# Kernel tuning notes

Measured on AMD Instinct MI355X. Metric: run time of the kernel, lower is better.

The kernel has to match this reference:

```python
"""One layer of a conditioned hybrid streaming-encoder trunk.

Inputs:  x (BATCH, SEQ, D_MODEL) float32 residual stream, c (BATCH, D_MODEL) float32
per-sequence conditioning vector, plus learned parameters.
Output:  (BATCH, SEQ, D_MODEL).

Layer = DeepNorm post-norm residual with adaLN shift/scale/gate from c:
  h  = LN(x) * (1 + scale1) + shift1
  y  = W_out( sig(gA) * Wa(FoX(h)) + sig(gB) * Wb(RWKV7(h)) )   (Griffin-style gated merge)
  x1 = LN1(alpha * x  + gate1 * y)
  h2 = LN(x1) * (1 + scale2) + shift2
  x2 = LN2(alpha * x1 + gate2 * SwiGLU(h2))
FoX heads and RWKV-7 heads take their columns from ONE combined input projection
(together with the two merge-gate logits). Both mixers are causal per frame, which
satisfies the chunk-causal constraint.
"""
import jax, jax.numpy as jnp
from jax import lax

D_MODEL = 2048
BATCH = 4
SEQ = 2048
DEPTH = 1

CHUNK = 64
Q_BLOCK = 128
FOX_HEADS = 8
FOX_HEAD_DIM = 128
FOX_WIDTH = FOX_HEADS * FOX_HEAD_DIM
RWKV_HEAD_DIM = 64
RWKV_HEADS = 16
RWKV_WIDTH = RWKV_HEADS * RWKV_HEAD_DIM
DECAY_LORA = 96
AAA_LORA = 96
GATE_LORA = 256
RWKV_LNX_EPS = 64e-5
D_FF = ((8 * D_MODEL // 3 + 255) // 256) * 256
DEEPNORM_ALPHA = (2.0 * DEPTH) ** 0.25
DEEPNORM_BETA = (8.0 * DEPTH) ** -0.25
LN_EPS = 1e-5
RMS_EPS = 1e-6
FOX_COLS = 4 * FOX_WIDTH + FOX_HEADS
RWKV_COLS = 3 * RWKV_WIDTH + DECAY_LORA + AAA_LORA + GATE_LORA
IN_COLS = FOX_COLS + RWKV_COLS + 2 * D_MODEL


def _layernorm(x):
    xf = x.astype(jnp.float32)
    mu = jnp.mean(xf, axis=-1, keepdims=True)
    var = jnp.mean(jnp.square(xf - mu), axis=-1, keepdims=True)
    return ((xf - mu) * lax.rsqrt(var + LN_EPS)).astype(x.dtype)


def _rmsnorm(x, g):
    xf = x.astype(jnp.float32)
    y = xf * lax.rsqrt(jnp.mean(jnp.square(xf), axis=-1, keepdims=True) + RMS_EPS)
    return y.astype(x.dtype) * g


def _forgetting_attention(q, k, v, log_f):
    """q,k,v: (B,H,S,Dh); log_f: (B,H,S) float32 log forget gates.
    logit[t,s] = q_t.k_s/sqrt(Dh) + sum_{s<j<=t} log f_j, per-frame causal."""
    s_len = q.shape[2]
    cum = jnp.cumsum(log_f, axis=-1)
    scale = FOX_HEAD_DIM ** -0.5
    outs = []
    for blk in range(s_len // Q_BLOCK):
        q0, q1 = blk * Q_BLOCK, (blk + 1) * Q_BLOCK
        qb = q[:, :, q0:q1]
        kb, vb = k[:, :, :q1], v[:, :, :q1]
        logits = jnp.einsum('bhqd,bhkd->bhqk', qb, kb).astype(jnp.float32) * scale
        logits = logits + cum[:, :, q0:q1, None] - cum[:, :, None, :q1]
        qpos = jnp.arange(q0, q1)[:, None]
        kpos = jnp.arange(q1)[None, :]
        logits = jnp.where(kpos <= qpos, logits, -jnp.inf)
        p = jax.nn.softmax(logits, axis=-1)
        outs.append(jnp.einsum('bhqk,bhkd->bhqd', p.astype(vb.dtype), vb))
    return jnp.concatenate(outs, axis=2)


def _rwkv7_recurrence(r, w, k, v, a, b):
    """Generalised delta-rule state update (RWKV-7), all inputs (B,S,H,N) float32.
    S_t = S_{t-1} (diag(w_t) + a_t^T b_t) + v_t^T k_t ;  y_t = S_t r_t."""
    bsz, _, heads, n = r.shape

    def step(state, inp):
        r_t, w_t, k_t, v_t, a_t, b_t = inp
        sa = jnp.einsum('bhvk,bhk->bhv', state, a_t)
        state = (state * w_t[:, :, None, :]
                 + sa[..., None] * b_t[:, :, None, :]
                 + v_t[..., None] * k_t[:, :, None, :])
        y = jnp.einsum('bhvk,bhk->bhv', state, r_t)
        return state, y

    xs = tuple(jnp.moveaxis(t, 1, 0) for t in (r, w, k, v, a, b))
    s0 = jnp.zeros((bsz, heads, n, n), jnp.float32)
    _, ys = lax.scan(step, s0, xs)
    return jnp.moveaxis(ys, 0, 1)


def setup_inputs(seed: int = 0) -> dict:
    key = jax.random.key(seed)
    ks = jax.random.split(key, 32)
    f32 = jnp.float32
    nrm = lambda i, shape, s: (jax.random.normal(ks[i], shape, f32) * s).astype(f32)
    D = D_MODEL
    return {
        "x": nrm(0, (BATCH, SEQ, D), 1.0),
        "c": nrm(1, (BATCH, D), 1.0),
        "w_ada": nrm(2, (D, 6 * D), 0.5 * D ** -0.5),
        "b_ada": nrm(3, (6 * D,), 0.01),
        "w_in": nrm(4, (D, IN_COLS), D ** -0.5),
        "b_fgate": 2.0 + nrm(5, (FOX_HEADS,), 0.5),
        "q_norm_g": 1.0 + nrm(6, (FOX_HEAD_DIM,), 0.02),
        "k_norm_g": 1.0 + nrm(7, (FOX_HEAD_DIM,), 0.02),
        "rwkv_mu": jax.random.uniform(ks[8], (RWKV_COLS,), f32, 0.1, 0.9),
        "rwkv_w0": nrm(9, (RWKV_WIDTH,), 0.5),
        "rwkv_w2": nrm(10, (DECAY_LORA, RWKV_WIDTH), 0.5 * DECAY_LORA ** -0.5),
        "rwkv_a0": nrm(11, (RWKV_WIDTH,), 0.1),
        "rwkv_a2": nrm(12, (AAA_LORA, RWKV_WIDTH), AAA_LORA ** -0.5),
        "rwkv_g2": nrm(13, (GATE_LORA, RWKV_WIDTH), GATE_LORA ** -0.5),
        "rwkv_k_k": 0.85 + nrm(14, (RWKV_WIDTH,), 0.02),
        "rwkv_k_a": 1.0 + nrm(15, (RWKV_WIDTH,), 0.02),
        "rwkv_r_k": nrm(16, (RWKV_HEADS, RWKV_HEAD_DIM), 0.1),
        "rwkv_lnx_g": 1.0 + nrm(17, (RWKV_WIDTH,), 0.02),
        "rwkv_lnx_b": nrm(18, (RWKV_WIDTH,), 0.01),
        "w_branch_a": nrm(19, (FOX_WIDTH, D), DEEPNORM_BETA * FOX_WIDTH ** -0.5),
        "w_branch_b": nrm(20, (RWKV_WIDTH, D), DEEPNORM_BETA * RWKV_WIDTH ** -0.5),
        "w_out": nrm(21, (D, D), DEEPNORM_BETA * D ** -0.5),
        "ln1_g": 1.0 + nrm(22, (D,), 0.02),
        "ln1_b": nrm(23, (D,), 0.01),
        "w_ffn_gu": nrm(24, (D, 2 * D_FF), D ** -0.5),
        "w_ffn_down": nrm(25, (D_FF, D), DEEPNORM_BETA * D_FF ** -0.5),
        "ln2_g": 1.0 + nrm(26, (D,), 0.02),
        "ln2_b": nrm(27, (D,), 0.01),
    }


def reference(x, c, w_ada, b_ada, w_in, b_fgate, q_norm_g, k_norm_g,
              rwkv_mu, rwkv_w0, rwkv_w2, rwkv_a0, rwkv_a2, rwkv_g2,
              rwkv_k_k, rwkv_k_a, rwkv_r_k, rwkv_lnx_g, rwkv_lnx_b,
              w_branch_a, w_branch_b, w_out, ln1_g, ln1_b,
              w_ffn_gu, w_ffn_down, ln2_g, ln2_b):
    assert x.shape[1] % CHUNK == 0
    B, S, _ = x.shape
    f32 = jnp.float32

    mod = jnp.einsum('bd,de->be', jax.nn.silu(c), w_ada) + b_ada
    shift1, scale1, gate1, shift2, scale2, gate2 = jnp.split(mod[:, None, :], 6, axis=-1)

    for _layer in range(DEPTH):
        h = _layernorm(x) * (1.0 + scale1) + shift1
        proj = jnp.einsum('bsd,de->bse', h, w_in)
        fox = proj[..., :FOX_COLS]
        rw = proj[..., FOX_COLS:FOX_COLS + RWKV_COLS]
        gate_a, gate_b = jnp.split(proj[..., FOX_COLS + RWKV_COLS:], 2, axis=-1)

        fq, fk, fv, f_og, f_logit = jnp.split(
            fox, [FOX_WIDTH, 2 * FOX_WIDTH, 3 * FOX_WIDTH, 4 * FOX_WIDTH], axis=-1)
        q = _rmsnorm(fq.reshape(B, S, FOX_HEADS, FOX_HEAD_DIM), q_norm_g)
        k = _rmsnorm(fk.reshape(B, S, FOX_HEADS, FOX_HEAD_DIM), k_norm_g)
        v = fv.reshape(B, S, FOX_HEADS, FOX_HEAD_DIM)
        log_f = jax.nn.log_sigmoid((f_logit + b_fgate).astype(f32))
        o = _forgetting_attention(q.transpose(0, 2, 1, 3), k.transpose(0, 2, 1, 3),
                                  v.transpose(0, 2, 1, 3), log_f.transpose(0, 2, 1))
        o = o.transpose(0, 2, 1, 3).reshape(B, S, FOX_WIDTH) * jax.nn.sigmoid(f_og)
        u_a = jnp.einsum('bse,ed->bsd', o, w_branch_a)

        rw_prev = jnp.pad(rw, ((0, 0), (1, 0), (0, 0)))[:, :-1]
        rw = rw + (rw_prev - rw) * rwkv_mu
        r, kr, vr, xw, xa, xg = jnp.split(
            rw, [RWKV_WIDTH, 2 * RWKV_WIDTH, 3 * RWKV_WIDTH, 3 * RWKV_WIDTH + DECAY_LORA,
                 3 * RWKV_WIDTH + DECAY_LORA + AAA_LORA], axis=-1)
        w_raw = -jax.nn.softplus(-(rwkv_w0 + jnp.tanh(xw) @ rwkv_w2)) - 0.5
        w = jnp.exp(-jnp.exp(w_raw.astype(f32)))
        a = jax.nn.sigmoid(rwkv_a0 + xa @ rwkv_a2)
        g = jax.nn.sigmoid(xg) @ rwkv_g2
        hs = lambda t: t.reshape(B, S, RWKV_HEADS, RWKV_HEAD_DIM).astype(f32)
        kk = hs(kr * rwkv_k_k)
        kk = kk / jnp.maximum(jnp.linalg.norm(kk, axis=-1, keepdims=True), 1e-12)
        kr = kr * (1.0 + (a - 1.0) * rwkv_k_a)
        rh, kh, vh, ah = hs(r), hs(kr), hs(vr), hs(a)
        y = _rwkv7_recurrence(rh, hs(w), kh, vh, -kk, kk * ah)
        mu_y = jnp.mean(y, axis=-1, keepdims=True)
        var_y = jnp.mean(jnp.square(y - mu_y), axis=-1, keepdims=True)
        y = (y - mu_y) * lax.rsqrt(var_y + RWKV_LNX_EPS)
        y = y.reshape(B, S, RWKV_WIDTH) * rwkv_lnx_g + rwkv_lnx_b
        bonus = jnp.sum(rh * kh * rwkv_r_k, axis=-1, keepdims=True) * vh
        y = (y + bonus.reshape(B, S, RWKV_WIDTH)).astype(x.dtype) * g
        u_b = jnp.einsum('bse,ed->bsd', y, w_branch_b)

        merged = jax.nn.sigmoid(gate_a) * u_a + jax.nn.sigmoid(gate_b) * u_b
        mix_out = jnp.einsum('bsd,de->bse', merged, w_out)
        x = _layernorm(DEEPNORM_ALPHA * x + gate1 * mix_out) * ln1_g + ln1_b

        h2 = _layernorm(x) * (1.0 + scale2) + shift2
        gu = jnp.einsum('bsd,df->bsf', h2, w_ffn_gu)
        ff_gate, ff_up = jnp.split(gu, 2, axis=-1)
        ffn = jnp.einsum('bsf,fd->bsd', jax.nn.silu(ff_gate) * ff_up, w_ffn_down)
        x = _layernorm(DEEPNORM_ALPHA * x + gate2 * ffn) * ln2_g + ln2_b

    return x
```

## Files before the change

kernel.hip:

```cpp
#include <hip/hip_runtime.h>
#include <hip/hip_bf16.h>
#include <hip/hip_cooperative_groups.h>
#include <cstdio>
#include <cstdint>
namespace cg = cooperative_groups;

namespace pg8 {
#define PG8_LAS __attribute__((address_space(3)))
typedef unsigned short bf16_t;
typedef short bf16x8 __attribute__((ext_vector_type(8)));
typedef float f32x4 __attribute__((ext_vector_type(4)));
typedef unsigned u32x4 __attribute__((ext_vector_type(4)));
constexpr int BM = 256, BK = 64, HALF = 128, HTB = HALF * BK * 2  , STAGE_BYTES = 8 * HTB, NXCD = 8, WGM = 8;

__host__ __device__ __forceinline__ int lds_byte(int r, int c) { const int st = (r >> 4) * 2 + (c >> 5), rr = r & 15, cc = c & 31, ob = rr * 64 + cc * 2; return st * 1024 + (ob ^ (((ob >> 9) & 1) << 5)); }
__host__ __device__ __forceinline__ void stage_rc(int b, int& R, int& C) { const int st = b / 1024, sb = b % 1024, swz = sb ^ (((sb >> 9) & 1) << 5); R = (st >> 1) * 16 + swz / 64; C = (st & 1) * 32 + (swz % 64) / 2; }
__host__ __device__ __forceinline__ int perm32(int rho) { const int n = rho >> 4, i = rho & 15; return 8 * (i >> 2) + 4 * n + (i & 3); }

struct Unit { int pm, pn; };
struct Gemm { const bf16_t* A; const bf16_t* Bt; int M, N, K; };

struct StaticOrder {
    int nM, nN, nwg, G, c;
    __host__ __device__ void init(int M, int N, int G_, int c_) { nM = M / BM; nN = N / BM; nwg = nM * nN; G = G_; c = c_; }
    __host__ __device__ bool next(int i, Unit& u) const {
        const long L = (long)i * G + c; if (L >= nwg) return false;
        int wgid = (int)L; { const int q = nwg / NXCD, r = nwg % NXCD, xcd = wgid % NXCD, off = wgid / NXCD; wgid = (xcd < r ? xcd * (q + 1) : r * (q + 1) + (xcd - r) * q) + off; }
        const int nig = WGM * nN, gid = wgid / nig, fm = gid * WGM, gsz = (nM - fm) < WGM ? (nM - fm) : WGM;
        u.pm = fm + ((wgid % nig) % gsz); u.pn = (wgid % nig) / gsz; return true;
    }
    __device__ __forceinline__ void a_ready(const Unit&) const {}
    __device__ __forceinline__ void done(const Unit&) const {}
};
__device__ __forceinline__ unsigned cvt_pk_bf16(float lo, float hi) { unsigned r; asm volatile("v_cvt_pk_bf16_f32 %0, %1, %2" : "=v"(r) : "v"(lo), "v"(hi)); return r; }
typedef float f32x2 __attribute__((ext_vector_type(2)));
template <class Epi, class Sched, bool ALIGN_EPI = false, bool SP2 = false>
__device__ __forceinline__ void gemm_phase(PG8_LAS unsigned char* lds, const Gemm g, const Sched& S, const Epi& E) {
    int tid = threadIdx.x; asm volatile("" : "+v"(tid));
    const int wid = __builtin_amdgcn_readfirstlane(tid >> 6), lane = tid & 63, wr = wid >> 2, wc = wid & 3, fr = lane & 15, fq = lane >> 4;
    const int K = g.K, nt = K / BK;
    unsigned voffA[2], voffB[2];
#pragma unroll
    for (int i = 0; i < 2; ++i) { int R, C; stage_rc(tid * 16 + i * 8192, R, C); const int Rb = Epi::PERM ? ((R & ~31) + perm32(R & 31)) : R;
        voffA[i] = (unsigned)(R * K + C) * 2u; voffB[i] = (unsigned)(Rb * K + C) * 2u; }
    const size_t kstep = (size_t)(BK * 2);
    const size_t hstep = (size_t)HALF * K * 2;
    const size_t tstep = 2 * hstep;
    const unsigned ldsw = (unsigned)wid * 1024u;
    const int aoff = lds_byte(wr * 64 + fr, fq * 8), boff = lds_byte(wc * 32 + fr, fq * 8);
#define PG8_SA(b, h) (((b) * 2 + (h)) * HTB)
#define PG8_SB(b, h) ((4 + (b) * 2 + (h)) * HTB)
#define PG8_STAGE(bufoff, gbase, voff) do { _Pragma("unroll") for (int _i = 0; _i < 2; ++_i) \
        __builtin_amdgcn_global_load_lds((const unsigned*)((const char*)(gbase) + (voff)[_i]), (PG8_LAS unsigned*)(lds + (bufoff) + ldsw + _i * 8192), 16, 0, 0); } while (0)
#define PG8_LDA(dst, b, h) do { _Pragma("unroll") for (int m = 0; m < 4; ++m) _Pragma("unroll") for (int k = 0; k < 2; ++k) dst[m][k] = *(const PG8_LAS bf16x8*)(lds + PG8_SA(b, h) + aoff + m * 2048 + k * 1024); } while (0)
#define PG8_LDB(dst, b, h) do { _Pragma("unroll") for (int n = 0; n < 2; ++n) _Pragma("unroll") for (int k = 0; k < 2; ++k) dst[n][k] = *(const PG8_LAS bf16x8*)(lds + PG8_SB(b, h) + boff + n * 2048 + k * 1024); } while (0)
#define PG8_MMA(ai, bj, At, Bt) do { __builtin_amdgcn_s_setprio(1); _Pragma("unroll") for (int m = 0; m < 4; ++m) _Pragma("unroll") for (int n = 0; n < 2; ++n) _Pragma("unroll") for (int k = 0; k < 2; ++k) \
        acc[ai][bj][m][n] = __builtin_amdgcn_mfma_f32_16x16x32_bf16(Bt[n][k], At[m][k], acc[ai][bj][m][n], 0, 0, 0); __builtin_amdgcn_s_setprio(0); } while (0)
#define PG8_WAIT_V(n) asm volatile("s_waitcnt vmcnt(" #n ")" ::: "memory")
#define PG8_WAIT_L(n) asm volatile("s_waitcnt lgkmcnt(" #n ")" ::: "memory")
#define PG8_BAR __builtin_amdgcn_s_barrier()
#define PG8_SCHED __builtin_amdgcn_sched_barrier(0)
    Unit cur, nxt; int ui = 0;
    if (!S.next(0, cur)) return;
    f32x4 acc[2][2][4][2];
#pragma unroll
    for (int a = 0; a < 2; ++a)
#pragma unroll
        for (int b = 0; b < 2; ++b)
#pragma unroll
            for (int m = 0; m < 4; ++m)
#pragma unroll
                for (int n = 0; n < 2; ++n) acc[a][b][m][n] = (f32x4){0.f, 0.f, 0.f, 0.f};
    bf16x8 At[4][2], B0[2][2], B1[2][2];
    const char* cA = (const char*)g.A + (size_t)cur.pm * tstep; const char* cB = (const char*)g.Bt + (size_t)cur.pn * tstep;
    S.a_ready(cur);
    if constexpr (SP2) {
        PG8_STAGE(PG8_SB(0, 0), cB, voffB); PG8_STAGE(PG8_SB(0, 1), cB + hstep, voffB); PG8_STAGE(PG8_SA(0, 0), cA, voffA); PG8_STAGE(PG8_SA(0, 1), cA + hstep, voffA);
        if (wr == 1) PG8_BAR;
        PG8_WAIT_V(2); PG8_BAR;
        PG8_STAGE(PG8_SB(1, 0), cB + kstep, voffB); PG8_STAGE(PG8_SA(1, 0), cA + kstep, voffA); PG8_STAGE(PG8_SB(1, 1), cB + hstep + kstep, voffB);
        PG8_WAIT_V(6); PG8_BAR;
    } else {
        PG8_STAGE(PG8_SB(0, 0), cB, voffB); PG8_STAGE(PG8_SA(0, 0), cA, voffA); PG8_STAGE(PG8_SB(0, 1), cB + hstep, voffB); PG8_STAGE(PG8_SA(0, 1), cA + hstep, voffA);
        if (wr == 1) PG8_BAR;
        PG8_WAIT_V(4); PG8_BAR;
        PG8_STAGE(PG8_SB(1, 0), cB + kstep, voffB); PG8_STAGE(PG8_SA(1, 0), cA + kstep, voffA); PG8_STAGE(PG8_SB(1, 1), cB + hstep + kstep, voffB);
        PG8_WAIT_V(6); PG8_BAR;
    }
    for (;;) {
        const bool has_next = S.next(ui + 1, nxt);
        const char* nA = has_next ? (const char*)g.A + (size_t)nxt.pm * tstep : cA; const char* nB = has_next ? (const char*)g.Bt + (size_t)nxt.pn * tstep : cB;
        for (int t = 0; t < nt; t += 2) {
            const bool last = (t == nt - 2);
            const char* a1 = cA + (size_t)(t + 1) * kstep;
            const char* a2 = last ? nA : cA + (size_t)(t + 2) * kstep; const char* b2 = last ? nB : cB + (size_t)(t + 2) * kstep;
            const char* a3 = a2 + kstep; const char* b3 = b2 + kstep;
            if (last && has_next) S.a_ready(nxt);
            if constexpr (SP2) {
            PG8_LDB(B0, 0, 0); PG8_LDB(B1, 0, 1); PG8_SCHED; PG8_LDA(At, 0, 0); PG8_STAGE(PG8_SA(1, 1), a1 + hstep, voffA);
            PG8_WAIT_V(8); PG8_WAIT_L(0); PG8_BAR; PG8_MMA(0, 0, At, B0); PG8_MMA(0, 1, At, B1); PG8_BAR; PG8_SCHED;
            PG8_LDA(At, 0, 1); PG8_STAGE(PG8_SB(0, 0), b2, voffB); PG8_STAGE(PG8_SB(0, 1), b2 + hstep, voffB); PG8_STAGE(PG8_SA(0, 0), a2, voffA);
            PG8_WAIT_V(8); PG8_WAIT_L(0); PG8_BAR; PG8_MMA(1, 0, At, B0); PG8_MMA(1, 1, At, B1); PG8_BAR; PG8_SCHED;
            PG8_LDB(B0, 1, 0); PG8_LDB(B1, 1, 1); PG8_SCHED; PG8_LDA(At, 1, 0); PG8_STAGE(PG8_SA(0, 1), a2 + hstep, voffA);
            PG8_WAIT_V(8); PG8_WAIT_L(0); PG8_BAR; PG8_MMA(0, 0, At, B0); PG8_MMA(0, 1, At, B1); PG8_BAR; PG8_SCHED;
            PG8_LDA(At, 1, 1); PG8_STAGE(PG8_SB(1, 0), b3, voffB); PG8_STAGE(PG8_SB(1, 1), b3 + hstep, voffB); PG8_STAGE(PG8_SA(1, 0), a3, voffA);
            PG8_WAIT_V(8); PG8_WAIT_L(0); PG8_BAR; PG8_MMA(1, 0, At, B0); PG8_MMA(1, 1, At, B1); PG8_BAR; PG8_SCHED;
            } else {
            PG8_LDB(B0, 0, 0); PG8_SCHED; PG8_LDA(At, 0, 0); PG8_STAGE(PG8_SA(1, 1), a1 + hstep, voffA);
            PG8_WAIT_L(8); PG8_BAR; PG8_WAIT_L(0); PG8_MMA(0, 0, At, B0); PG8_BAR; PG8_SCHED;
            PG8_LDB(B1, 0, 1); PG8_STAGE(PG8_SB(0, 0), b2, voffB);
            PG8_BAR; PG8_WAIT_L(0); PG8_MMA(0, 1, At, B1); PG8_BAR;
            PG8_LDA(At, 0, 1); PG8_STAGE(PG8_SA(0, 0), a2, voffA);
            PG8_BAR; PG8_WAIT_L(0); PG8_MMA(1, 0, At, B0); PG8_BAR; PG8_SCHED;
            PG8_STAGE(PG8_SB(0, 1), b2 + hstep, voffB);
            PG8_WAIT_V(6); PG8_BAR; PG8_MMA(1, 1, At, B1); PG8_BAR;
            PG8_LDB(B0, 1, 0); PG8_SCHED; PG8_LDA(At, 1, 0); PG8_STAGE(PG8_SA(0, 1), a2 + hstep, voffA);
            PG8_WAIT_L(8); PG8_BAR; PG8_WAIT_L(0); PG8_MMA(0, 0, At, B0); PG8_BAR; PG8_SCHED;
            PG8_LDB(B1, 1, 1); PG8_STAGE(PG8_SB(1, 0), b3, voffB);
            PG8_BAR; PG8_WAIT_L(0); PG8_MMA(0, 1, At, B1); PG8_BAR;
            PG8_LDA(At, 1, 1); PG8_STAGE(PG8_SA(1, 0), a3, voffA);
            PG8_BAR; PG8_WAIT_L(0); PG8_MMA(1, 0, At, B0); PG8_BAR; PG8_SCHED;
            PG8_STAGE(PG8_SB(1, 1), b3 + hstep, voffB);
            PG8_WAIT_V(6); PG8_BAR; PG8_MMA(1, 1, At, B1); PG8_BAR;
            }
        }
        if constexpr (ALIGN_EPI) { if (wr == 0) PG8_BAR; }
        if constexpr (!Epi::AFTER_DRAIN) { E(acc, cur, wr, wc, fr, fq); S.done(cur); }
        if (!has_next) break;
#pragma unroll
        for (int a = 0; a < 2; ++a)
#pragma unroll
            for (int b = 0; b < 2; ++b)
#pragma unroll
                for (int m = 0; m < 4; ++m)
#pragma unroll
                    for (int n = 0; n < 2; ++n) acc[a][b][m][n] = (f32x4){0.f, 0.f, 0.f, 0.f};
        cur = nxt; cA = nA; cB = nB; ++ui;
        if constexpr (ALIGN_EPI) { if (wr == 1) PG8_BAR; }
    }
    PG8_WAIT_V(0);
    if constexpr (!ALIGN_EPI) { if (wr == 0) PG8_BAR; }
    PG8_BAR;
    if constexpr (Epi::AFTER_DRAIN) { E.fused(acc, cur, wr, wc, fr, fq, lds, wid, lane); S.done(cur); }
#undef PG8_SA
#undef PG8_SB
#undef PG8_STAGE
#undef PG8_LDA
#undef PG8_LDB
// ... 326 lines not shown
    }
};
struct EpiLora { static constexpr bool PERM = false, AFTER_DRAIN = false;
    const float* w0; const float* a0; const float* k_a; float* WD; float* BB; float* KS; const float* KK; bf16_t* G;
    __device__ __forceinline__ void operator()(const f32x4 (&acc)[2][2][4][2], const Unit& u, int wr, int wc, int fr, int fq) const {
        const int row0 = u.pm * BM + wr * 64 + fr, sel = u.pn >> 2, cb = (u.pn & 3) * BM + wc * 32 + 4 * fq;
#pragma unroll
        for (int bj = 0; bj < 2; ++bj)
#pragma unroll
            for (int n = 0; n < 2; ++n) { const int c = cb + bj * HALF + n * 16;
                if (sel == 0) { const f32x4 wv = *(const f32x4*)(w0 + c);
#pragma unroll
                    for (int ai = 0; ai < 2; ++ai)
#pragma unroll
                        for (int m = 0; m < 4; ++m) { const size_t off = (size_t)(row0 + ai * HALF + m * 16) * 1024 + c; f32x4 o;
#pragma unroll
                            for (int i = 0; i < 4; ++i) { const float x = wv[i] + acc[ai][bj][m][n][i];
                                const float wraw = fminf(x, 0.f) - __logf(1.f + __expf(-fabsf(x))) - 0.5f; o[i] = __expf(-__expf(wraw)); }
                            *(f32x4*)(WD + off) = o; }
                } else if (sel == 1) { const f32x4 av = *(const f32x4*)(a0 + c), kav = *(const f32x4*)(k_a + c);
#pragma unroll
                    for (int ai = 0; ai < 2; ++ai)
#pragma unroll
                        for (int m = 0; m < 4; ++m) { const size_t off = (size_t)(row0 + ai * HALF + m * 16) * 1024 + c;
                            const size_t offk = (size_t)(row0 + ai * HALF + m * 16) * KSP + c; const f32x4 kk = *(const f32x4*)(KK + off), ks = *(const f32x4*)(KS + offk); f32x4 ob, ok;
#pragma unroll
                            for (int i = 0; i < 4; ++i) { const float a = sigm(av[i] + acc[ai][bj][m][n][i]); ob[i] = kk[i] * a; ok[i] = ks[i] * (1.f + (a - 1.f) * kav[i]); }
                            *(f32x4*)(BB + off) = ob; *(f32x4*)(KS + offk) = ok; }
                } else {
#pragma unroll
                    for (int ai = 0; ai < 2; ++ai)
#pragma unroll
                        for (int m = 0; m < 4; ++m) { const size_t off = (size_t)(row0 + ai * HALF + m * 16) * 1024 + c; const f32x4 v = acc[ai][bj][m][n];
                            u32x2 w; w.x = cvt_pk_bf16(v[0], v[1]); w.y = cvt_pk_bf16(v[2], v[3]); *(u32x2*)(G + off) = w; }
                } }
    }
};
template <int PASS> struct EpiMerge { static constexpr bool PERM = true, AFTER_DRAIN = false; const bf16_t* SG; float* TMP; bf16_t* MG;
    __device__ __forceinline__ void operator()(const f32x4 (&acc)[2][2][4][2], const Unit& u, int wr, int wc, int fr, int fq) const {
        const int row0 = u.pm * BM + wr * 64 + fr, col0 = u.pn * BM + wc * 32 + 8 * fq;
#pragma unroll
        for (int ai = 0; ai < 2; ++ai)
#pragma unroll
            for (int m = 0; m < 4; ++m) { const int row = row0 + ai * HALF + m * 16;
#pragma unroll
                for (int bj = 0; bj < 2; ++bj) { const int c = col0 + bj * HALF; const u32x4 s = *(const u32x4*)(SG + (size_t)row * PBP + c);
                    f32x4 v0 = acc[ai][bj][m][0], v1 = acc[ai][bj][m][1];
                    v0 = v0 * (f32x4){bflo(s.x), bfhi(s.x), bflo(s.y), bfhi(s.y)}; v1 = v1 * (f32x4){bflo(s.z), bfhi(s.z), bflo(s.w), bfhi(s.w)};
                    float* tp = TMP + (size_t)row * DM + c;
                    if (PASS == 1) { *(f32x4*)tp = v0; *(f32x4*)(tp + 4) = v1; }
                    else { v0 = v0 + *(const f32x4*)tp; v1 = v1 + *(const f32x4*)(tp + 4); *(u32x4*)(MG + (size_t)row * DM + c) = pack8(v0, v1); } } }
    }
};
struct EpiRes { static constexpr bool PERM = false, AFTER_DRAIN = false; const float* X; float* OUT; const float* gate;
    __device__ __forceinline__ void operator()(const f32x4 (&acc)[2][2][4][2], const Unit& u, int wr, int wc, int fr, int fq) const {
        const int row0 = u.pm * BM + wr * 64 + fr, col0 = u.pn * BM + wc * 32 + 4 * fq; const float* gp = gate + (size_t)(u.pm >> 3) * NMOD;
#pragma unroll
        for (int bj = 0; bj < 2; ++bj)
#pragma unroll
            for (int n = 0; n < 2; ++n) { const int c = col0 + bj * HALF + n * 16; const f32x4 gv = *(const f32x4*)(gp + c);
#pragma unroll
                for (int ai = 0; ai < 2; ++ai)
#pragma unroll
                    for (int m = 0; m < 4; ++m) { const size_t off = (size_t)(row0 + ai * HALF + m * 16) * DM + c;
                        const f32x4 xv = *(const f32x4*)(X + off); *(f32x4*)(OUT + off) = xv * ALPHA + gv * acc[ai][bj][m][n]; } }
    }
};
struct EpiSwiGLU { static constexpr bool PERM = true, AFTER_DRAIN = false; bf16_t* ACT;
    __device__ __forceinline__ void operator()(const f32x4 (&acc)[2][2][4][2], const Unit& u, int wr, int wc, int fr, int fq) const {
        const int row0 = u.pm * BM + wr * 64 + fr, col0 = u.pn * HALF + wc * 32 + 8 * fq;
#pragma unroll
        for (int ai = 0; ai < 2; ++ai)
#pragma unroll
            for (int m = 0; m < 4; ++m) { const f32x4 g0 = acc[ai][0][m][0], g1 = acc[ai][0][m][1], u0 = acc[ai][1][m][0], u1 = acc[ai][1][m][1];
                const f32x4 a0 = g0 * sig4(g0) * u0, a1 = g1 * sig4(g1) * u1;
                *(u32x4*)(ACT + (size_t)(row0 + ai * HALF + m * 16) * DFF + col0) = pack8(a0, a1); }
    }
};
}
__device__ __forceinline__ int q_pop(unsigned* ctr, int lane) { unsigned v = 0u; if (lane == 0) v = __hip_atomic_fetch_add(ctr, 1u, __ATOMIC_RELAXED, __HIP_MEMORY_SCOPE_AGENT); return (int)__builtin_amdgcn_readfirstlane(v); }
struct MapId { __device__ __forceinline__ int operator()(int n) const { return n; } };
struct MapWin { __device__ __forceinline__ int operator()(int n) const {
    return n < 4096 ? n : n < 8192 ? 7624 + (n - 4096) : n < 11712 ? 4104 + (n - 8192) : n < 11720 ? 4096 + (n - 11712) : -1; } };
struct MapGu { __device__ __forceinline__ int operator()(int n) const { const int pn = n >> 8, j = n & 255; return j < 128 ? 128 * pn + j : DFF + 128 * pn + (j - 128); } };
template <class Map>
__device__ __forceinline__ void transpose_item(const float* W, int ldw, bf16_t* WT, int Kd, int kb, int nb, LAS float* scr, int lane, Map map) {
    const int k0 = 64 * kb, n0 = 32 * nb; const int src = map(n0 + (lane & 31));
    const float* wp = W + (size_t)(k0 + (lane >> 5)) * ldw + (src >= 0 ? src : 0);
    float tv[32];
#pragma unroll
    for (int i = 0; i < 32; ++i) tv[i] = src >= 0 ? __builtin_nontemporal_load(wp + (size_t)(2 * i) * ldw) : 0.f;
#pragma unroll
    for (int i = 0; i < 32; ++i) scr[(2 * i + (lane >> 5)) * 33 + (lane & 31)] = tv[i];
    LDS_WAIT();
    const int c = lane & 7;
#pragma unroll
    for (int j = 0; j < 4; ++j) { const int n = (lane >> 3) + 8 * j; const LAS float* s = scr + (8 * c) * 33 + n;
        u32x4 o; o.x = pk2(s[0 * 33], s[1 * 33]); o.y = pk2(s[2 * 33], s[3 * 33]); o.z = pk2(s[4 * 33], s[5 * 33]); o.w = pk2(s[6 * 33], s[7 * 33]);
        *(u32x4*)(WT + (size_t)(n0 + n) * Kd + k0 + 8 * c) = o; }
    LDS_WAIT();
}
__device__ __forceinline__ void ln_stats(const f32x4 (&v)[8], float& mean, float& rstd) {
    float s = 0.f;
#pragma unroll
    for (int j = 0; j < 8; ++j) s += (v[j][0] + v[j][1]) + (v[j][2] + v[j][3]);
    mean = wave_sum(s) * (1.f / DM); float q = 0.f;
// ... 204 lines not shown
        if (sum == G) break;
        __builtin_amdgcn_s_sleep(1);
        if ((++sp & 255u) == 0u) { if (xb_ld(&bar[XB_TMO])) break; if (sp > XB_SPIN_CAP) { atomicAdd(&bar[XB_TMO], 1u); break; } }
    }
    nloc = mine > 0u ? mine : 1u; nx = cnt > 0u ? cnt : 1u;
}

__device__ __forceinline__ void xcd_barrier(const XcdBarrier& b) {
    asm volatile("s_waitcnt vmcnt(0)" ::: "memory");
    __syncthreads();
    if (threadIdx.x == 0) {
        unsigned* bar = b.bar;
        __builtin_amdgcn_s_waitcnt(0);
        unsigned nloc = b.st[0], nx = b.st[1];
        if (nloc == 0u) { xcd_barrier_complete(bar, b.x, nloc, nx); b.st[0] = nloc; b.st[1] = nx; }
        const unsigned old = xb_add(&bar[XB_XSUB(b.x)], 1u);
        const unsigned gen = old / nloc;
        if (old + 1u == (gen + 1u) * nloc) {
            __builtin_amdgcn_fence(__ATOMIC_RELEASE, "agent");
            asm volatile("s_waitcnt vmcnt(0)" ::: "memory");
            const unsigned og = xb_add(&bar[XB_TOP], 1u);
            const unsigned tg = og / nx;
            if (og + 1u == (tg + 1u) * nx) xb_add(&bar[XB_TOPGEN], 1u);
            else XB_SPIN(xb_ld(&bar[XB_TOPGEN]) == tg, bar);
            __builtin_amdgcn_fence(__ATOMIC_ACQUIRE, "agent");
            xb_add(&bar[XB_XGEN(b.x)], 1u);
            asm volatile("s_waitcnt vmcnt(0)" ::: "memory");
        } else {
            XB_SPIN(xb_ld(&bar[XB_XGEN(b.x)]) == gen, bar);
            __builtin_amdgcn_fence(__ATOMIC_ACQUIRE, "agent");
            asm volatile("s_waitcnt vmcnt(0)" ::: "memory");
        }
    }
    __syncthreads();
}
#ifndef REP_P0
#define REP_P0 1
#endif
#ifndef REP_P3
#define REP_P3 1
#endif
#ifndef REP_REC
#define REP_REC 1
#endif
#ifndef REP_P10
#define REP_P10 1
#endif
#ifndef REP_P2
#define REP_P2 1
#endif
#ifndef REP_ATT
#define REP_ATT 1
#endif
#ifndef REP_SYNC
#define REP_SYNC 0
#endif
__global__ void __launch_bounds__(512) mk_fwd(Params p) {
    extern __shared__ __attribute__((aligned(16))) unsigned char lds_raw[];
    cg::grid_group grid = cg::this_grid();
    LAS unsigned char* lds = (LAS unsigned char*)lds_raw;
    if (threadIdx.x < 2) ((LAS unsigned*)(lds + 131072))[threadIdx.x] = 0u;
    __syncthreads();
    const XcdBarrier bar = xcd_barrier_post((unsigned*)(p.ws + WS_BAR), (volatile LAS unsigned*)(lds + 131072));
    const int G = gridDim.x, blk = blockIdx.x, NGW = G * 8;
#define PHASE_IDS() int tid = threadIdx.x; asm volatile("" : "+v"(tid)); const int lane = tid & 63, wave = __builtin_amdgcn_readfirstlane(tid >> 6), gw = blk * 8 + wave; (void)gw; (void)lane; LAS float* scr = (LAS float*)(lds + wave * 8704); (void)scr
    unsigned char* ws = p.ws;
    float* MOD = (float*)(ws + WS_MOD); float* CUM = (float*)(ws + WS_CUM); float* PART = (float*)(ws + WS_PART);
    bf16_t* XN = (bf16_t*)(ws + WS_XN); bf16_t* PBF = (bf16_t*)(ws + WS_PBF); float* PF32 = (float*)(ws + WS_PF32);

    for (int rep_ = 0; rep_ < REP_P0; ++rep_) {
        PHASE_IDS();
        __syncthreads();
        LAS float* sl = (LAS float*)(lds + 73728);
        for (int i = tid; i < NB * DM; i += 512) { const float v = p.in[1][i]; sl[i] = v * sigm(v); }
        __syncthreads();
        constexpr int I_MOD = 16 * 48, I_IN = 32 * (NPROJ / 32), I_OUT = 32 * 64, I_A = 16 * 64;
        const int vgw = wave * G + blk, ntr = I_IN + I_OUT + 2 * I_A;
        for (int r = vgw; r < I_MOD; r += 8 * G) {
            const int ks = r / 48, cc = r % 48;
            const float* wp = p.in[2] + (size_t)(ks * 128) * NMOD + cc * 256 + lane * 4;
            f32x4 a0 = {0.f, 0.f, 0.f, 0.f}, a1 = a0, a2 = a0, a3 = a0;
#pragma unroll 16
            for (int rr = 0; rr < 128; ++rr) { const f32x4 w = __builtin_nontemporal_load((const f32x4*)(wp + (size_t)rr * NMOD)); const int d = ks * 128 + rr;
                a0 += w * sl[d]; a1 += w * sl[DM + d]; a2 += w * sl[2 * DM + d]; a3 += w * sl[3 * DM + d]; }
            float* pp = PART + (size_t)(ks * 4) * NMOD + cc * 256 + lane * 4;
            *(f32x4*)pp = a0; *(f32x4*)(pp + NMOD) = a1; *(f32x4*)(pp + 2 * NMOD) = a2; *(f32x4*)(pp + 3 * NMOD) = a3;
        }
        const bool bal = (G == 256);
        const int t_lo = bal ? (vgw < 768 ? 3 * vgw : 2304 + 11 * (vgw - 768)) : vgw, t_n = bal ? (vgw < 768 ? 3 : 11) : ntr, t_st = bal ? 1 : 8 * G;
        for (int k = 0; k < t_n; ++k) {
            int r = t_lo + k * t_st; if (r >= ntr) break;
            if (r < I_IN) { transpose_item(p.in[4], 11720, (bf16_t*)(ws + WS_WIN), DM, r / (NPROJ / 32), r % (NPROJ / 32), scr, lane, MapWin()); continue; } r -= I_IN;
            if (r < I_OUT) { transpose_item(p.in[21], DM, (bf16_t*)(ws + WS_WOUT), DM, r / 64, r % 64, scr, lane, MapId()); continue; } r -= I_OUT;
            if (r < I_A) { transpose_item(p.in[19], DM, (bf16_t*)(ws + WS_WA), 1024, r / 64, r % 64, scr, lane, MapId()); continue; } r -= I_A;
            transpose_item(p.in[20], DM, (bf16_t*)(ws + WS_WB), 1024, r / 64, r % 64, scr, lane, MapId());
        }
        bf16_t* WL = (bf16_t*)(ws + WS_WLORA);
        for (int idx = blk * 512 + tid; idx < 3072 * 64; idx += G * 512) {
            const int n = idx % 3072, kc = idx / 3072, k0 = kc * 8; float v[8];
#pragma unroll
            for (int i = 0; i < 8; ++i) { const int k = k0 + i; float x = 0.f;
                if (n < 1024) { if (k < 96) x = p.in[10][(size_t)k * 1024 + n]; }
                else if (n < 2048) { if (k >= 128 && k < 224) x = p.in[12][(size_t)(k - 128) * 1024 + (n - 1024)]; }
                else { if (k >= 256) x = p.in[13][(size_t)(k - 256) * 1024 + (n - 2048)]; }
                v[i] = x; }
            u32x4 o; o.x = pk2(v[0], v[1]); o.y = pk2(v[2], v[3]); o.z = pk2(v[4], v[5]); o.w = pk2(v[6], v[7]);
            *(u32x4*)(WL + (size_t)n * 512 + k0) = o;
        }
    }
    grid.sync();
    for (int rep_ = 0; rep_ < REP_SYNC; ++rep_) xcd_barrier(bar);

    {
        PHASE_IDS();
        LAS float* lsm = (LAS float*)lds;
        for (int rb = blk; rb < MT / 32; rb += G) {
            const int b = rb / 64;
            __syncthreads();
            for (int i = tid; i < 2 * DM; i += 512) { float s = p.in[3][i];
#pragma unroll
                for (int ks = 0; ks < 16; ++ks) s += PART[(size_t)(ks * 4 + b) * NMOD + i];
                lsm[i] = s; }
            __syncthreads();
            for (int rr = wave; rr < 32; rr += 16) { const int row = rb * 32 + rr, row2 = row + 8;
                const float* xr = p.in[0] + (size_t)row * DM + lane * 4; const float* xr2 = p.in[0] + (size_t)row2 * DM + lane * 4; f32x4 v[8], u[8];
#pragma unroll
                for (int j = 0; j < 8; ++j) { v[j] = __builtin_nontemporal_load((const f32x4*)(xr + j * 256)); u[j] = __builtin_nontemporal_load((const f32x4*)(xr2 + j * 256)); }
                float mean, rstd, mean2, rstd2; ln_stats(v, mean, rstd); ln_stats(u, mean2, rstd2);
                bf16_t* orow = XN + (size_t)row * DM + lane * 4; bf16_t* orow2 = XN + (size_t)row2 * DM + lane * 4;
#pragma unroll
                for (int j = 0; j < 8; ++j) { const int c = j * 256 + lane * 4; const f32x4 sh = *(const LAS f32x4*)(lsm + c), sc = *(const LAS f32x4*)(lsm + DM + c);
                    const f32x4 o = (v[j] - mean) * rstd * (sc + 1.f) + sh; u32x2 w; w.x = pk2(o[0], o[1]); w.y = pk2(o[2], o[3]); *(u32x2*)(orow + j * 256) = w;
                    const f32x4 o2 = (u[j] - mean2) * rstd2 * (sc + 1.f) + sh; u32x2 w2; w2.x = pk2(o2[0], o2[1]); w2.y = pk2(o2[2], o2[3]); *(u32x2*)(orow2 + j * 256) = w2; } }
        }
        for (int i = blk * 512 + tid; i < NB * NMOD; i += G * 512) { const int b = i / NMOD, col = i % NMOD; float s = p.in[3][col];
#pragma unroll
            for (int ks = 0; ks < 16; ++ks) s += PART[(size_t)(ks * 4 + b) * NMOD + col];
            MOD[i] = s; }
    }
    xcd_barrier(bar);

    for (int rep_ = 0; rep_ < REP_P2; ++rep_) {
        {
        pg8::StaticOrder S; S.init(MT, NBF, G, blk);
        pg8::Gemm g{XN, (const bf16_t*)(ws + WS_WIN), MT, NBF, DM}; pg8::EpiProjBf E{PBF};
        pg8::gemm_phase<pg8::EpiProjBf, pg8::StaticOrder, false, true>(lds, g, S, E);
        }
        {
        pg8::StaticOrder S; S.init(MT, NF32, G, blk);
        pg8::Gemm g{XN, (const bf16_t*)(ws + WS_WIN) + (size_t)NBF * DM, MT, NF32, DM}; pg8::EpiF32 E{PF32, NF32};
        pg8::gemm_phase<pg8::EpiF32, pg8::StaticOrder, false, true>(lds, g, S, E);
        }
    }
    xcd_barrier(bar);

    for (int rep_ = 0; rep_ < REP_P3; ++rep_) {
        PHASE_IDS();
        __syncthreads();
        LAS float* wsum = (LAS float*)lds;
        for (int job = blk; job < 32; job += G) {
            const int b = job >> 3, h = job & 7; const float bias = p.in[5][h]; const int t0 = tid * 4; float l[4];
#pragma unroll
            for (int i = 0; i < 4; ++i) { const float x = PF32[(size_t)(b * SEQ + t0 + i) * NF32 + 3520 + h] + bias; l[i] = fminf(x, 0.f) - log1pf(expf(-fabsf(x))); }
            l[1] += l[0]; l[2] += l[1]; l[3] += l[2];
            const float tot = l[3]; float sc = tot;
#pragma unroll
            for (int o = 1; o < 64; o <<= 1) { const float n = __shfl_up(sc, o); if (lane >= o) sc += n; }
            __syncthreads();
            if (lane == 63) wsum[wave] = sc;
            __syncthreads();
            float woff = 0.f;
            for (int w = 0; w < wave; ++w) woff += wsum[w];
            const float base = woff + sc - tot;
            *(f32x4*)(CUM + (size_t)job * SEQ + t0) = (f32x4){base + l[0], base + l[1], base + l[2], base + l[3]};
        }
        for (int row = gw; row < MT; row += NGW) prep_row(p, row, lane);
    }
    xcd_barrier(bar);

    {
        pg8::StaticOrder S; S.init(MT, 3072, G, blk);
        pg8::Gemm g{(const bf16_t*)(ws + WS_ACAT), (const bf16_t*)(ws + WS_WLORA), MT, 3072, 512};
        pg8::EpiLora E{p.in[9], p.in[11], p.in[15], (float*)(ws + WS_WD), (float*)(ws + WS_BB), (float*)(ws + WS_PBF), (const float*)(ws + WS_KK), (bf16_t*)(ws + WS_G)};
        pg8::gemm_phase<pg8::EpiLora, pg8::StaticOrder, true, true>(lds, g, S, E);
    }
    xcd_barrier(bar);

    {
        PHASE_IDS();
        const int NREC = G / 2;
        if (blk < NREC) {
            for (int rep_ = 0; rep_ < REP_REC; ++rep_)
            for (int job = blk; job < 128; job += NREC)
                rwkv_job(lds, job, (const float*)(ws + WS_KK), (const float*)(ws + WS_WD), (const float*)(ws + WS_BB), (const float*)(ws + WS_PBF), p.out, p.out + (size_t)MT * 1024, (float*)(ws + WS_YRAW), tid, wave, lane);
        } else {
            const int AW = G - NREC, total = 128 * REP_ATT; int L = blk - NREC;
            if (L < total) {
                const fabt* Qn = (const fabt*)(ws + WS_QN); const fabt* Kn = (const fabt*)(ws + WS_KN); const fabt* Vb = (const fabt*)(ws + WS_PBF) + 2048; fabt* O = (fabt*)(ws + WS_O);
                constexpr int W = 1 << 20; char* ldsc = (char*)lds_raw;
                int pass = 0; fa::BlockRef<fabt, fabt> cur = fa_ref(L, 0, Qn, Kn, Vb, O, CUM);
                fa::Seam<fabt> S;
                fa::causal_swa_prime<fabt, fabt, 1024, 1024, PBP>(cur, W, ldsc, S);
                for (;;) {
                    const bool more_pass = pass == 0, more_item = L + AW < total, last = !more_pass && !more_item;
                    int passn = pass + 1, Ln = L;
                    if (!more_pass) { passn = 0; Ln = more_item ? L + AW : L; }
                    const fa::BlockRef<fabt, fabt> nxt = last ? cur : fa_ref(Ln, passn, Qn, Kn, Vb, O, CUM);
                    fa::causal_swa_block<fabt, fabt, 1024, 1024, PBP>(cur, nxt, SEQ, W, ldsc, S);
                    if (last) break;
                    cur = nxt; pass = passn; L = Ln;
                }
            }
            __syncthreads();
            const int aw = (blk - NREC) * 8 + wave, AWV = AW * 8;
            for (int r = aw; r < (DFF / 64) * 64; r += AWV) transpose_item(p.in[25], DM, (bf16_t*)(ws + WS_WDOWN), DFF, r / 64, r % 64, scr, lane, MapId());
            for (int r = aw; r < 32 * (2 * DFF / 32); r += AWV) transpose_item(p.in[24], 2 * DFF, (bf16_t*)(ws + WS_WGU), DM, r / (2 * DFF / 32), r % (2 * DFF / 32), scr, lane, MapGu());
        }
    }
    xcd_barrier(bar);

    {
        PHASE_IDS();
        for (int row = gw; row < MT; row += NGW) post_row(p, row, lane);
    }
    xcd_barrier(bar);

    {
        pg8::StaticOrder S; S.init(MT, DM, G, blk);
        { pg8::Gemm g{(const bf16_t*)(ws + WS_O), (const bf16_t*)(ws + WS_WA), MT, DM, 1024}; pg8::EpiMerge<1> E{PBF + 4096, p.out, (bf16_t*)(ws + WS_MERGED)};
          pg8::gemm_phase<pg8::EpiMerge<1>, pg8::StaticOrder, true, true>(lds, g, S, E); }
        { pg8::Gemm g{(const bf16_t*)(ws + WS_KN), (const bf16_t*)(ws + WS_WB), MT, DM, 1024}; pg8::EpiMerge<2> E{PBF + 6144, p.out, (bf16_t*)(ws + WS_MERGED)};
          pg8::gemm_phase<pg8::EpiMerge<2>, pg8::StaticOrder, true, true>(lds, g, S, E); }
    }
    xcd_barrier(bar);

    {
        pg8::StaticOrder S; S.init(MT, DM, G, blk);
        pg8::Gemm g{(const bf16_t*)(ws + WS_MERGED), (const bf16_t*)(ws + WS_WOUT), MT, DM, DM}; pg8::EpiRes E{p.in[0], p.out, MOD + 2 * DM};
        pg8::gemm_phase<pg8::EpiRes, pg8::StaticOrder, true, true>(lds, g, S, E);
    }
    xcd_barrier(bar);

    { PHASE_IDS();
    for (int row = gw; row < MT; row += 2 * NGW) {
        const int row2 = row + NGW < MT ? row + NGW : row;
        float* xr = p.out + (size_t)row * DM + lane * 4; float* xr2 = p.out + (size_t)row2 * DM + lane * 4; f32x4 v[8], u[8];
#pragma unroll
        for (int j = 0; j < 8; ++j) { v[j] = *(const f32x4*)(xr + j * 256); u[j] = *(const f32x4*)(xr2 + j * 256); }
        float mean, rstd, mean2, rstd2; ln_stats(v, mean, rstd); ln_stats(u, mean2, rstd2);
#pragma unroll
        for (int j = 0; j < 8; ++j) { const int c = j * 256 + lane * 4; const f32x4 g = *(const f32x4*)(p.in[22] + c), b = *(const f32x4*)(p.in[23] + c);
            v[j] = (v[j] - mean) * rstd * g + b; u[j] = (u[j] - mean2) * rstd2 * g + b; *(f32x4*)(xr + j * 256) = v[j]; if (row2 != row) *(f32x4*)(xr2 + j * 256) = u[j]; }
        ln_stats(v, mean, rstd); ln_stats(u, mean2, rstd2);
        const float* mb = MOD + (size_t)(row / SEQ) * NMOD; const float* mb2 = MOD + (size_t)(row2 / SEQ) * NMOD;
        bf16_t* orow = XN + (size_t)row * DM + lane * 4; bf16_t* orow2 = XN + (size_t)row2 * DM + lane * 4;
#pragma unroll
        for (int j = 0; j < 8; ++j) { const int c = j * 256 + lane * 4;
            { const f32x4 sh = *(const f32x4*)(mb + 3 * DM + c), sc = *(const f32x4*)(mb + 4 * DM + c);
              const f32x4 o = (v[j] - mean) * rstd * (sc + 1.f) + sh; u32x2 w; w.x = pk2(o[0], o[1]); w.y = pk2(o[2], o[3]); *(u32x2*)(orow + j * 256) = w; }
            if (row2 != row) { const f32x4 sh = *(const f32x4*)(mb2 + 3 * DM + c), sc = *(const f32x4*)(mb2 + 4 * DM + c);
              const f32x4 o = (u[j] - mean2) * rstd2 * (sc + 1.f) + sh; u32x2 w; w.x = pk2(o[0], o[1]); w.y = pk2(o[2], o[3]); *(u32x2*)(orow2 + j * 256) = w; } }
    } }
    xcd_barrier(bar);

    for (int rep_ = 0; rep_ < REP_P10; ++rep_) {
        pg8::StaticOrder S; S.init(MT, 2 * DFF, G, blk);
        pg8::Gemm g{XN, (const bf16_t*)(ws + WS_WGU), MT, 2 * DFF, DM}; pg8::EpiSwiGLU E{PBF};
        pg8::gemm_phase<pg8::EpiSwiGLU, pg8::StaticOrder, false, true>(lds, g, S, E);
    }
    xcd_barrier(bar);

    {
        pg8::StaticOrder S; S.init(MT, DM, G, blk);
        pg8::Gemm g{PBF, (const bf16_t*)(ws + WS_WDOWN), MT, DM, DFF}; pg8::EpiRes E{p.out, p.out, MOD + 5 * DM};
        pg8::gemm_phase<pg8::EpiRes, pg8::StaticOrder, true, true>(lds, g, S, E);
    }
    xcd_barrier(bar);

    { PHASE_IDS();
    for (int row = gw; row < MT; row += 2 * NGW) {
        const int row2 = row + NGW < MT ? row + NGW : row;
        float* xr = p.out + (size_t)row * DM + lane * 4; float* xr2 = p.out + (size_t)row2 * DM + lane * 4; f32x4 v[8], u[8];
#pragma unroll
        for (int j = 0; j < 8; ++j) { v[j] = *(const f32x4*)(xr + j * 256); u[j] = *(const f32x4*)(xr2 + j * 256); }
        float mean, rstd, mean2, rstd2; ln_stats(v, mean, rstd); ln_stats(u, mean2, rstd2);
#pragma unroll
        for (int j = 0; j < 8; ++j) { const int c = j * 256 + lane * 4; const f32x4 g = *(const f32x4*)(p.in[26] + c), b = *(const f32x4*)(p.in[27] + c);
            *(f32x4*)(xr + j * 256) = (v[j] - mean) * rstd * g + b; if (row2 != row) *(f32x4*)(xr2 + j * 256) = (u[j] - mean2) * rstd2 * g + b; }
    } }
}

extern "C" void kernel_launch(void* const* d_in, const int* in_sizes, int n_in, void* d_out, int out_size, void* d_ws, size_t ws_size, hipStream_t stream) {
    static int grid_blocks = 0;
    if (grid_blocks == 0) {
        if (n_in != 28 || out_size != MT * DM || ws_size < WS_END) { fprintf(stderr, "kernel_launch: unexpected shapes (n_in %d out %d ws %zu, need %zu)\n", n_in, out_size, ws_size, (size_t)WS_END); grid_blocks = -1; return; }
        int dev = 0, cus = 0, per_cu = 0;
        hipGetDevice(&dev);
        hipDeviceGetAttribute(&cus, hipDeviceAttributeMultiprocessorCount, dev);
        hipFuncSetAttribute((const void*)mk_fwd, hipFuncAttributeMaxDynamicSharedMemorySize, LDS_BYTES);
        hipOccupancyMaxActiveBlocksPerMultiprocessor(&per_cu, (const void*)mk_fwd, 512, LDS_BYTES);
        if (per_cu < 1 || cus < 1) { fprintf(stderr, "kernel_launch: occupancy query failed (%d x %d)\n", cus, per_cu); grid_blocks = -1; return; }
        grid_blocks = cus * per_cu;
        if (grid_blocks > 256) grid_blocks = 256;
    }
    if (grid_blocks < 0) return;
    if (hipMemsetAsync((char*)d_ws + WS_BAR, 0, 65536, stream) != hipSuccess) { fprintf(stderr, "kernel_launch: memset of the barrier words failed\n"); return; }
    Params p{};
    for (int i = 0; i < 28; ++i) p.in[i] = (const float*)d_in[i];
    p.out = (float*)d_out; p.ws = (unsigned char*)d_ws;
    void* args[] = {&p};
    hipError_t e = hipLaunchCooperativeKernel((const void*)mk_fwd, dim3(grid_blocks), dim3(512), args, LDS_BYTES, stream);
    if (e != hipSuccess) fprintf(stderr, "cooperative launch failed: %s (grid %d)\n", hipGetErrorString(e), grid_blocks);
}
```

Baseline: 1.643 ms.

## Fuse the two branch GEMMs into one dual-K GEMM with mid-loop rescale

Merges the FoX-branch and RWKV-branch output projections into a single GEMM phase that runs over both K ranges back to back. Partway through the K loop it rescales the accumulator by the ratio of the two sigmoid gates, then multiplies by gate B in the epilogue. This drops one full output tile write and re-read, plus one pass of tile scheduling. The price is a rcp-based division that needs a clamp, which can cost accuracy when gate B is tiny. The change also sets ALIGN_EPI on several other GEMM phases and adds repeat macros for profiling.

```diff
diff --git a/kernel.hip b/kernel.hip
--- a/kernel.hip
+++ b/kernel.hip
@@ -18,7 +18,7 @@
 __host__ __device__ __forceinline__ int perm32(int rho) { const int n = rho >> 4, i = rho & 15; return 8 * (i >> 2) + 4 * n + (i & 3); }
 
 struct Unit { int pm, pn; };
-struct Gemm { const bf16_t* A; const bf16_t* Bt; int M, N, K; };
+struct Gemm { const bf16_t* A; const bf16_t* Bt; int M, N, K; const bf16_t* A2 = nullptr; const bf16_t* Bt2 = nullptr; };
 
 struct StaticOrder {
     int nM, nN, nwg, G, c;
@@ -34,11 +34,11 @@
 };
 __device__ __forceinline__ unsigned cvt_pk_bf16(float lo, float hi) { unsigned r; asm volatile("v_cvt_pk_bf16_f32 %0, %1, %2" : "=v"(r) : "v"(lo), "v"(hi)); return r; }
 typedef float f32x2 __attribute__((ext_vector_type(2)));
-template <class Epi, class Sched, bool ALIGN_EPI = false, bool SP2 = false>
+template <class Epi, class Sched, bool ALIGN_EPI = false, bool SP2 = false, bool DUAL = false>
 __device__ __forceinline__ void gemm_phase(PG8_LAS unsigned char* lds, const Gemm g, const Sched& S, const Epi& E) {
     int tid = threadIdx.x; asm volatile("" : "+v"(tid));
     const int wid = __builtin_amdgcn_readfirstlane(tid >> 6), lane = tid & 63, wr = wid >> 2, wc = wid & 3, fr = lane & 15, fq = lane >> 4;
-    const int K = g.K, nt = K / BK;
+    const int K = g.K, HT = K / BK, nt = DUAL ? 2 * HT : HT;
     unsigned voffA[2], voffB[2];
 #pragma unroll
     for (int i = 0; i < 2; ++i) { int R, C; stage_rc(tid * 16 + i * 8192, R, C); const int Rb = Epi::PERM ? ((R & ~31) + perm32(R & 31)) : R;
@@ -89,11 +89,14 @@
     }
     for (;;) {
         const bool has_next = S.next(ui + 1, nxt);
+        const char* cA2 = DUAL ? (const char*)g.A2 + (size_t)cur.pm * tstep - (size_t)HT * kstep : cA; const char* cB2 = DUAL ? (const char*)g.Bt2 + (size_t)cur.pn * tstep - (size_t)HT * kstep : cB;
         const char* nA = has_next ? (const char*)g.A + (size_t)nxt.pm * tstep : cA; const char* nB = has_next ? (const char*)g.Bt + (size_t)nxt.pn * tstep : cB;
         for (int t = 0; t < nt; t += 2) {
             const bool last = (t == nt - 2);
-            const char* a1 = cA + (size_t)(t + 1) * kstep;
-            const char* a2 = last ? nA : cA + (size_t)(t + 2) * kstep; const char* b2 = last ? nB : cB + (size_t)(t + 2) * kstep;
+            const char* bA0 = (DUAL && t >= HT) ? cA2 : cA; const char* bA2 = (DUAL && t + 2 >= HT) ? cA2 : cA; const char* bB2 = (DUAL && t + 2 >= HT) ? cB2 : cB;
+            if constexpr (DUAL) { if (t == HT) E.mid(acc, cur, wr, wc, fr, fq); }
+            const char* a1 = bA0 + (size_t)(t + 1) * kstep;
+            const char* a2 = last ? nA : bA2 + (size_t)(t + 2) * kstep; const char* b2 = last ? nB : bB2 + (size_t)(t + 2) * kstep;
             const char* a3 = a2 + kstep; const char* b3 = b2 + kstep;
             if (last && has_next) S.a_ready(nxt);
             if constexpr (SP2) {
@@ -526,6 +529,35 @@
                     else { v0 = v0 + *(const f32x4*)tp; v1 = v1 + *(const f32x4*)(tp + 4); *(u32x4*)(MG + (size_t)row * DM + c) = pack8(v0, v1); } } }
     }
 };
+struct EpiMergeDual { static constexpr bool PERM = true, AFTER_DRAIN = false; const bf16_t* SGA; const bf16_t* SGB; bf16_t* MG;
+    __device__ __forceinline__ void mid(f32x4 (&acc)[2][2][4][2], const Unit& u, int wr, int wc, int fr, int fq) const {
+        int row0 = u.pm * BM + wr * 64 + fr, col0 = u.pn * BM + wc * 32 + 8 * fq;
+        asm volatile("" : "+v"(row0), "+v"(col0));
+#pragma unroll
+        for (int ai = 0; ai < 2; ++ai)
+#pragma unroll
+            for (int m = 0; m < 4; ++m) { const size_t ro = (size_t)(row0 + ai * HALF + m * 16) * PBP;
+#pragma unroll
+                for (int bj = 0; bj < 2; ++bj) { const int c = col0 + bj * HALF; const u32x4 a = *(const u32x4*)(SGA + ro + c), b = *(const u32x4*)(SGB + ro + c);
+#define MRG_R(x, y) ((x) * __builtin_amdgcn_rcpf(fmaxf((y), 1e-20f)))
+                    acc[ai][bj][m][0] = acc[ai][bj][m][0] * (f32x4){MRG_R(bflo(a.x), bflo(b.x)), MRG_R(bfhi(a.x), bfhi(b.x)), MRG_R(bflo(a.y), bflo(b.y)), MRG_R(bfhi(a.y), bfhi(b.y))};
+                    acc[ai][bj][m][1] = acc[ai][bj][m][1] * (f32x4){MRG_R(bflo(a.z), bflo(b.z)), MRG_R(bfhi(a.z), bfhi(b.z)), MRG_R(bflo(a.w), bflo(b.w)), MRG_R(bfhi(a.w), bfhi(b.w))};
+#undef MRG_R
+                }
+                asm volatile("" ::: "memory"); }
+    }
+    __device__ __forceinline__ void operator()(const f32x4 (&acc)[2][2][4][2], const Unit& u, int wr, int wc, int fr, int fq) const {
+        const int row0 = u.pm * BM + wr * 64 + fr, col0 = u.pn * BM + wc * 32 + 8 * fq;
+#pragma unroll
+        for (int ai = 0; ai < 2; ++ai)
+#pragma unroll
+            for (int m = 0; m < 4; ++m) { const int row = row0 + ai * HALF + m * 16;
+#pragma unroll
+                for (int bj = 0; bj < 2; ++bj) { const int c = col0 + bj * HALF; const u32x4 s = *(const u32x4*)(SGB + (size_t)row * PBP + c);
+                    const f32x4 v0 = acc[ai][bj][m][0] * (f32x4){bflo(s.x), bfhi(s.x), bflo(s.y), bfhi(s.y)}, v1 = acc[ai][bj][m][1] * (f32x4){bflo(s.z), bfhi(s.z), bflo(s.w), bfhi(s.w)};
+                    *(u32x4*)(MG + (size_t)row * DM + c) = pack8(v0, v1); } }
+    }
+};
 struct EpiRes { static constexpr bool PERM = false, AFTER_DRAIN = false; const float* X; float* OUT; const float* gate;
     __device__ __forceinline__ void operator()(const f32x4 (&acc)[2][2][4][2], const Unit& u, int wr, int wc, int fr, int fq) const {
         const int row0 = u.pm * BM + wr * 64 + fr, col0 = u.pn * BM + wc * 32 + 4 * fq; const float* gp = gate + (size_t)(u.pm >> 3) * NMOD;
@@ -836,6 +868,12 @@
 #ifndef REP_ATT
 #define REP_ATT 1
 #endif
+#ifndef REP_P7B
+#define REP_P7B 1
+#endif
+#ifndef REP_P8
+#define REP_P8 1
+#endif
 #ifndef REP_SYNC
 #define REP_SYNC 0
 #endif
@@ -928,12 +966,12 @@
         {
         pg8::StaticOrder S; S.init(MT, NBF, G, blk);
         pg8::Gemm g{XN, (const bf16_t*)(ws + WS_WIN), MT, NBF, DM}; pg8::EpiProjBf E{PBF};
-        pg8::gemm_phase<pg8::EpiProjBf, pg8::StaticOrder, false, true>(lds, g, S, E);
+        pg8::gemm_phase<pg8::EpiProjBf, pg8::StaticOrder, true, true>(lds, g, S, E);
         }
         {
         pg8::StaticOrder S; S.init(MT, NF32, G, blk);
         pg8::Gemm g{XN, (const bf16_t*)(ws + WS_WIN) + (size_t)NBF * DM, MT, NF32, DM}; pg8::EpiF32 E{PF32, NF32};
-        pg8::gemm_phase<pg8::EpiF32, pg8::StaticOrder, false, true>(lds, g, S, E);
+        pg8::gemm_phase<pg8::EpiF32, pg8::StaticOrder, true, true>(lds, g, S, E);
         }
     }
     xcd_barrier(bar);
@@ -1009,16 +1047,15 @@
     }
     xcd_barrier(bar);
 
-    {
+    for (int rep_ = 0; rep_ < REP_P7B; ++rep_) {
         pg8::StaticOrder S; S.init(MT, DM, G, blk);
-        { pg8::Gemm g{(const bf16_t*)(ws + WS_O), (const bf16_t*)(ws + WS_WA), MT, DM, 1024}; pg8::EpiMerge<1> E{PBF + 4096, p.out, (bf16_t*)(ws + WS_MERGED)};
-          pg8::gemm_phase<pg8::EpiMerge<1>, pg8::StaticOrder, true, true>(lds, g, S, E); }
-        { pg8::Gemm g{(const bf16_t*)(ws + WS_KN), (const bf16_t*)(ws + WS_WB), MT, DM, 1024}; pg8::EpiMerge<2> E{PBF + 6144, p.out, (bf16_t*)(ws + WS_MERGED)};
-          pg8::gemm_phase<pg8::EpiMerge<2>, pg8::StaticOrder, true, true>(lds, g, S, E); }
+        pg8::Gemm g{(const bf16_t*)(ws + WS_O), (const bf16_t*)(ws + WS_WA), MT, DM, 1024, (const bf16_t*)(ws + WS_KN), (const bf16_t*)(ws + WS_WB)};
+        pg8::EpiMergeDual E{PBF + 4096, PBF + 6144, (bf16_t*)(ws + WS_MERGED)};
+        pg8::gemm_phase<pg8::EpiMergeDual, pg8::StaticOrder, true, true, true>(lds, g, S, E);
     }
     xcd_barrier(bar);
 
-    {
+    for (int rep_ = 0; rep_ < REP_P8; ++rep_) {
         pg8::StaticOrder S; S.init(MT, DM, G, blk);
         pg8::Gemm g{(const bf16_t*)(ws + WS_MERGED), (const bf16_t*)(ws + WS_WOUT), MT, DM, DM}; pg8::EpiRes E{p.in[0], p.out, MOD + 2 * DM};
         pg8::gemm_phase<pg8::EpiRes, pg8::StaticOrder, true, true>(lds, g, S, E);
@@ -1050,7 +1087,7 @@
     for (int rep_ = 0; rep_ < REP_P10; ++rep_) {
         pg8::StaticOrder S; S.init(MT, 2 * DFF, G, blk);
         pg8::Gemm g{XN, (const bf16_t*)(ws + WS_WGU), MT, 2 * DFF, DM}; pg8::EpiSwiGLU E{PBF};
-        pg8::gemm_phase<pg8::EpiSwiGLU, pg8::StaticOrder, false, true>(lds, g, S, E);
+        pg8::gemm_phase<pg8::EpiSwiGLU, pg8::StaticOrder, true, true>(lds, g, S, E);
     }
     xcd_barrier(bar);
 
```

Result: no change. 1.636 ms, median of 2 (-0.4%).
